# Kernel optimization log

Hardware: AMD Instinct MI355X
Metric: run time of the kernel (lower is better)

The kernel has to match this reference:

```python
"""Two-layer hybrid decoder trunk with adaLN conditioning.

Layer 0 (even): one combined input projection feeds two parallel head groups:
  A = short gated convolution  y_a = Bg * conv3(Cg * xa)   (8 channel groups x 128)
  B = chunked causal spatial-gating MLP  y_b = u * (tril(W_s) norm(v) + b)  (8 head groups x 128, chunks of 128)
  each branch is multiplied by its own SiLU gate path, then concatenated -> one output projection.
Layer 1 (odd): stick-breaking attention (16 heads x 64, QK-norm, no positional encoding,
  strictly causal), multiplied by a SiLU gate path -> output projection.
Every layer: x += gate(c) * mixer(RMSNorm(x) * (1 + scale(c)) + shift(c)).

Inputs:  x (BATCH, SEQ, D_MODEL) f32, c (BATCH, D_MODEL) f32, plus weights.
Output:  (BATCH, SEQ, D_MODEL).
"""
import jax, jax.numpy as jnp
from jax import lax

D_MODEL = 1024
BATCH = 2
SEQ = 8192
DEPTH = 2

D_A = D_MODEL
CONV_W = 3
D_B = D_MODEL
DH_B = 128
G_B = D_B // DH_B
CHUNK = 128
D_C = D_MODEL
DH_C = 64
H_C = D_C // DH_C
QBLK = 128

IN_AB = 4 * D_A + 3 * D_B
IN_C = 4 * D_C
N_EVEN = (DEPTH + 1) // 2
N_ODD = DEPTH // 2
EPS = 1e-6


def rms_norm(x, g):
    xf = x.astype(jnp.float32)
    y = xf * lax.rsqrt(jnp.mean(xf * xf, axis=-1, keepdims=True) + EPS)
    return (y * g.astype(jnp.float32)).astype(x.dtype)


def conv_sgmlp_mixer(h, w_in, conv_w, sg_norm, sg_w, sg_b, w_out):
    """Parallel head groups A (short gated conv) and B (chunked spatial gating)."""
    bsz, s, _ = h.shape
    proj = h @ w_in
    cuts = [D_A, 2 * D_A, 3 * D_A, 4 * D_A, 4 * D_A + D_B, 4 * D_A + 2 * D_B]
    a_b, a_c, a_x, a_z, b_u, b_v, b_z = jnp.split(proj, cuts, axis=-1)
    conv = lax.conv_general_dilated(
        a_c * a_x, conv_w[:, None, :].astype(h.dtype), window_strides=(1,),
        padding=[(CONV_W - 1, 0)], dimension_numbers=('NWC', 'WIO', 'NWC'),
        feature_group_count=D_A)
    y_a = a_b * conv * jax.nn.silu(a_z)
    nc = s // CHUNK
    v = rms_norm(b_v.reshape(bsz, nc, CHUNK, G_B, DH_B), sg_norm)
    mask = jnp.tril(jnp.ones((CHUNK, CHUNK), dtype=bool))
    w_s = jnp.where(mask[None], sg_w, 0.0)
    sgate = jnp.einsum('gts,bcsgd->bctgd', w_s, v) + sg_b.T[:, :, None]
    y_b = b_u * sgate.reshape(bsz, s, D_B) * jax.nn.silu(b_z)
    return jnp.concatenate([y_a, y_b], axis=-1) @ w_out


def stick_breaking_attention(q, k, v):
    """q, k, v: (B, S, H, dh). A[t,s] = beta_ts * prod_{s<j<t}(1 - beta_tj), s < t."""
    bsz, s, h, dh = q.shape
    nb = s // QBLK
    qf = q.astype(jnp.float32) * (dh ** -0.5)
    kf = k.astype(jnp.float32)
    vf = v.astype(jnp.float32)
    q_blocks = qf.reshape(bsz, nb, QBLK, h, dh).transpose(1, 0, 2, 3, 4)
    key_pos = jnp.arange(s)

    def block(args):
        qb, i = args
        qpos = i * QBLK + jnp.arange(QBLK)
        z = jnp.einsum('bthd,bshd->bhts', qb, kf)
        causal = key_pos[None, :] < qpos[:, None]
        log_beta = jax.nn.log_sigmoid(z)
        log_1mb = jnp.where(causal, log_beta - z, 0.0)
        suffix = lax.cumsum(log_1mb, axis=3, reverse=True) - log_1mb
        w = jnp.where(causal, jnp.exp(log_beta + suffix), 0.0)
        return jnp.einsum('bhts,bshd->bthd', w, vf)

    out = lax.map(block, (q_blocks, jnp.arange(nb)))
    return out.transpose(1, 0, 2, 3, 4).reshape(bsz, s, h, dh).astype(q.dtype)


def stick_breaking_mixer(h, w_in, q_norm, k_norm, w_out):
    bsz, s, _ = h.shape
    q, k, v, z = jnp.split(h @ w_in, 4, axis=-1)
    q = rms_norm(q.reshape(bsz, s, H_C, DH_C), q_norm)
    k = rms_norm(k.reshape(bsz, s, H_C, DH_C), k_norm)
    v = v.reshape(bsz, s, H_C, DH_C)
    o = stick_breaking_attention(q, k, v).reshape(bsz, s, D_C)
    return (o * jax.nn.silu(z)) @ w_out


def setup_inputs(seed: int = 0) -> dict:
    key = jax.random.key(seed)
    ks = jax.random.split(key, 16)

    def nrm(k, shape, scale):
        return jax.random.normal(k, shape, jnp.float32) * scale

    return {
        "x": nrm(ks[0], (BATCH, SEQ, D_MODEL), 1.0),
        "c": nrm(ks[1], (BATCH, D_MODEL), 1.0),
        "ln_g": 1.0 + nrm(ks[2], (DEPTH, D_MODEL), 0.1),
        "ada_w": nrm(ks[3], (DEPTH, D_MODEL, 3 * D_MODEL), D_MODEL ** -0.5),
        "ada_b": nrm(ks[4], (DEPTH, 3 * D_MODEL), 0.1),
        "w_in_ab": nrm(ks[5], (N_EVEN, D_MODEL, IN_AB), D_MODEL ** -0.5),
        "conv_w": nrm(ks[6], (N_EVEN, CONV_W, D_A), CONV_W ** -0.5),
        "sg_norm": 1.0 + nrm(ks[7], (N_EVEN, G_B, DH_B), 0.1),
        "sg_w": nrm(ks[8], (N_EVEN, G_B, CHUNK, CHUNK), CHUNK ** -0.5),
        "sg_b": 1.0 + nrm(ks[9], (N_EVEN, G_B, CHUNK), 0.1),
        "w_out_ab": nrm(ks[10], (N_EVEN, D_A + D_B, D_MODEL), (D_A + D_B) ** -0.5),
        "w_in_c": nrm(ks[11], (N_ODD, D_MODEL, IN_C), D_MODEL ** -0.5),
        "q_norm": 1.0 + nrm(ks[12], (N_ODD, DH_C), 0.1),
        "k_norm": 1.0 + nrm(ks[13], (N_ODD, DH_C), 0.1),
        "w_out_c": nrm(ks[14], (N_ODD, D_C, D_MODEL), D_C ** -0.5),
    }


def reference(x, c, ln_g, ada_w, ada_b, w_in_ab, conv_w, sg_norm, sg_w, sg_b,
              w_out_ab, w_in_c, q_norm, k_norm, w_out_c):
    c_act = jax.nn.silu(c)
    for l in range(DEPTH):
        mod = c_act @ ada_w[l] + ada_b[l]
        shift, scale, gate = jnp.split(mod, 3, axis=-1)
        h = rms_norm(x, ln_g[l]) * (1.0 + scale[:, None, :]) + shift[:, None, :]
        i = l // 2
        if l % 2 == 0:
            out = conv_sgmlp_mixer(h, w_in_ab[i], conv_w[i], sg_norm[i], sg_w[i],
                                   sg_b[i], w_out_ab[i])
        else:
            out = stick_breaking_mixer(h, w_in_c[i], q_norm[i], k_norm[i], w_out_c[i])
        x = x + gate[:, None, :] * out
    return x
```

## Files before the change

### kernel.hip

```cpp
#include <hip/hip_runtime.h>
#include <hip/hip_cooperative_groups.h>
#include <cstdio>
#include <cstdint>
namespace cg = cooperative_groups;

#ifndef MK_MULTI
#define MK_MULTI 0
#endif

#define LAS __attribute__((address_space(3)))
typedef unsigned short bf16_t;
typedef short bf16x8 __attribute__((ext_vector_type(8)));
typedef float f32x4 __attribute__((ext_vector_type(4)));
typedef float f32x16 __attribute__((ext_vector_type(16)));
typedef unsigned u32x4 __attribute__((ext_vector_type(4)));
typedef unsigned u32x2 __attribute__((ext_vector_type(2)));

constexpr int BATCH = 2, SEQ = 8192, D = 1024, M = BATCH * SEQ;
constexpr int IN_AB = 7168, IN_C = 4096;
constexpr float EPS = 1e-6f;
constexpr int NWAVES = 8, NTHR = 512;
constexpr float LOG2E = 1.4426950408889634f;

constexpr size_t MiB = 1u << 20;
// ... 237 lines not shown
#pragma unroll
                for (int n = 0; n < 2; ++n) s4[bj][n] = *(const f32x4*)(sw + bt * 4096 + 3072 + col0 + bj * HALF + 4 * n);
#pragma unroll
            for (int ai = 0; ai < 2; ++ai)
#pragma unroll
                for (int m = 0; m < 4; ++m) { bf16_t* rowp = Q + 2 * (size_t)M * D + (size_t)(row0 + ai * HALF + m * 16) * D + col0;
#pragma unroll
                    for (int bj = 0; bj < 2; ++bj) { f32x4 v0 = acc[ai][bj][m][0] * rs[ai][m] + s4[bj][0], v1 = acc[ai][bj][m][1] * rs[ai][m] + s4[bj][1];
#pragma unroll
                        for (int j = 0; j < 4; ++j) { v0[j] = silu_f(v0[j]); v1[j] = silu_f(v1[j]); }
                        u32x4 w; w.x = cvt_pk_bf16(v0[0], v0[1]); w.y = cvt_pk_bf16(v0[2], v0[3]); w.z = cvt_pk_bf16(v1[0], v1[1]); w.w = cvt_pk_bf16(v1[2], v1[3]);
                        *(u32x4*)(rowp + bj * HALF) = w; } }
        } else {
            const bool isq = u.pn < 4; bf16_t* O = Q + (size_t)(u.pn >> 2) * ((size_t)M * D); const float* nw = qn; if (!isq) nw = kn; const float sc = isq ? (LOG2E * 0.125f) : 1.0f;
            const int col0 = (u.pn & 3) * BM + 64 * wc + 8 * fq;
            f32x4 w4[2][2], s4[2][2];
#pragma unroll
            for (int bj = 0; bj < 2; ++bj)
#pragma unroll
                for (int n = 0; n < 2; ++n) { w4[bj][n] = *(const f32x4*)(nw + 32 * bj + 8 * fq + 4 * n); s4[bj][n] = *(const f32x4*)(sw + bt * 4096 + (u.pn >> 2) * 1024 + col0 + 32 * bj + 4 * n); }
#pragma unroll
            for (int ai = 0; ai < 2; ++ai)
#pragma unroll
                for (int m = 0; m < 4; ++m) {
                    f32x4 v[2][2]; float ss = 0.f;
#pragma unroll
                    for (int bj = 0; bj < 2; ++bj)
#pragma unroll
                        for (int n = 0; n < 2; ++n) { v[bj][n] = acc[ai][bj][m][n] * rs[ai][m] + s4[bj][n]; const f32x4 t = v[bj][n]; ss += (t[0] * t[0] + t[1] * t[1]) + (t[2] * t[2] + t[3] * t[3]); }
                    ss += __shfl_xor(ss, 16); ss += __shfl_xor(ss, 32);
                    const float rq = __builtin_amdgcn_rsqf(ss * (1.0f / 64.0f) + EPS) * sc;
                    bf16_t* rowp = O + (size_t)(row0 + ai * HALF + m * 16) * D + col0;
#pragma unroll
                    for (int bj = 0; bj < 2; ++bj) { const f32x4 v0 = v[bj][0] * rq * w4[bj][0], v1 = v[bj][1] * rq * w4[bj][1];
                        u32x4 w; w.x = cvt_pk_bf16(v0[0], v0[1]); w.y = cvt_pk_bf16(v0[2], v0[3]); w.z = cvt_pk_bf16(v1[0], v1[1]); w.w = cvt_pk_bf16(v1[2], v1[3]);
                        *(u32x4*)(rowp + 32 * bj) = w; } }
        }
    }
};
template <bool STATS> struct EpiRes {
    static constexpr bool PERM = true;
    const void* base; void* out; const float* gate; const float* lng; const float* scale; bf16_t* xm; float* ssq;
    __device__ __forceinline__ void operator()(const f32x4 (&acc)[2][2][4][2], const Unit& u, int wr, int wc, int fr, int fq) const {
        const int row0 = u.pm * BM + wr * 64 + fr, col0 = u.pn * BM + wc * 32 + 8 * fq, bt = (u.pm * BM) / SEQ;
        f32x4 gv[2][2], mv[2][2];
#pragma unroll
        for (int bj = 0; bj < 2; ++bj)
#pragma unroll
            for (int n = 0; n < 2; ++n) { gv[bj][n] = *(const f32x4*)(gate + bt * 3072 + col0 + bj * HALF + 4 * n);
                if (STATS) mv[bj][n] = *(const f32x4*)(lng + col0 + bj * HALF + 4 * n) * (*(const f32x4*)(scale + bt * 3072 + col0 + bj * HALF + 4 * n) + 1.0f); }
        constexpr int MB = STATS ? 2 : 4;
#pragma unroll
        for (int ai = 0; ai < 2; ++ai)
#pragma unroll
        for (int mb = 0; mb < 4; mb += MB) {
            f32x4 bf[MB][2][2]; u32x4 bh[MB][2];
#pragma unroll
            for (int mm = 0; mm < MB; ++mm) { const size_t off = (size_t)(row0 + ai * HALF + (mb + mm) * 16) * D + col0;
#pragma unroll
                for (int bj = 0; bj < 2; ++bj) {
                    if (STATS) { bf[mm][bj][0] = *(const f32x4*)((const float*)base + off + bj * HALF); bf[mm][bj][1] = *(const f32x4*)((const float*)base + off + bj * HALF + 4); }
                    else bh[mm][bj] = *(const u32x4*)((const bf16_t*)base + off + bj * HALF); } }
#pragma unroll
            for (int mm = 0; mm < MB; ++mm) { const int m = mb + mm; const int row = row0 + ai * HALF + m * 16; const size_t off = (size_t)row * D + col0; float ss = 0.f;
#pragma unroll
                for (int bj = 0; bj < 2; ++bj) { f32x4 b0, b1;
                    if (STATS) { b0 = bf[mm][bj][0]; b1 = bf[mm][bj][1]; }
                    else { const u32x4 t = bh[mm][bj]; b0 = (f32x4){bf_lo(t.x), bf_hi(t.x), bf_lo(t.y), bf_hi(t.y)}; b1 = (f32x4){bf_lo(t.z), bf_hi(t.z), bf_lo(t.w), bf_hi(t.w)}; }
                    const f32x4 o0 = b0 + gv[bj][0] * acc[ai][bj][m][0], o1 = b1 + gv[bj][1] * acc[ai][bj][m][1];
                    if (STATS) { u32x4 w; w.x = cvt_pk_bf16(o0[0], o0[1]); w.y = cvt_pk_bf16(o0[2], o0[3]); w.z = cvt_pk_bf16(o1[0], o1[1]); w.w = cvt_pk_bf16(o1[2], o1[3]);
                        *(u32x4*)((bf16_t*)out + off + bj * HALF) = w;
                        ss += (o0[0] * o0[0] + o0[1] * o0[1]) + (o0[2] * o0[2] + o0[3] * o0[3]) + (o1[0] * o1[0] + o1[1] * o1[1]) + (o1[2] * o1[2] + o1[3] * o1[3]);
                        const f32x4 x0 = o0 * mv[bj][0], x1 = o1 * mv[bj][1];
                        u32x4 w2; w2.x = cvt_pk_bf16(x0[0], x0[1]); w2.y = cvt_pk_bf16(x0[2], x0[3]); w2.z = cvt_pk_bf16(x1[0], x1[1]); w2.w = cvt_pk_bf16(x1[2], x1[3]);
                        *(u32x4*)(xm + off + bj * HALF) = w2; }
                    else { *(f32x4*)((float*)out + off + bj * HALF) = o0; *(f32x4*)((float*)out + off + bj * HALF + 4) = o1; } }
                if (STATS) { ss += __shfl_xor(ss, 16); ss += __shfl_xor(ss, 32); if (fq == 0) ssq[(size_t)row * 16 + u.pn * 4 + wc] = ss; } }
        }
    }
};
}

#define XB_TMO      128
#define XB_XCNT(j)  (256  + 64 * (j))
#define XB_XSUB(j)  (1280 + 64 * (j))
#define XB_XGEN(j)  (2304 + 64 * (j))
#define XB_TOP      3328
#define XB_TOPGEN   3392
#define XCD_BAR_WORDS 3456
#define XB_SPIN_CAP (1u << 18)
__device__ __forceinline__ unsigned xb_ld(unsigned* p)              { return __hip_atomic_load(p, __ATOMIC_RELAXED, __HIP_MEMORY_SCOPE_AGENT); }
__device__ __forceinline__ unsigned xb_add(unsigned* p, unsigned v) { return __hip_atomic_fetch_add(p, v, __ATOMIC_RELAXED, __HIP_MEMORY_SCOPE_AGENT); }
__device__ __forceinline__ unsigned xb_xcc_id() { return (unsigned)__builtin_amdgcn_s_getreg((3 << 11) | 20) & 0xFu; }
#define XB_SPIN(cond, bar) do { unsigned _sp = 0; while (cond) { __builtin_amdgcn_s_sleep(1); \
    if ((++_sp & 255u) == 0u) { if (xb_ld(&(bar)[XB_TMO])) break; if (_sp > XB_SPIN_CAP) { atomicAdd(&(bar)[XB_TMO], 1u); break; } } } } while (0)
struct XcdBarrier { unsigned* bar; unsigned x; volatile LAS unsigned* st; };
__device__ __forceinline__ XcdBarrier xcd_barrier_post(unsigned* bar, volatile LAS unsigned* st) {
    XcdBarrier b; b.bar = bar; b.x = xb_xcc_id(); b.st = st;
    if (threadIdx.x == 0) (void)xb_add(&bar[XB_XCNT(b.x)], 1u);
    return b;
}
__device__ __forceinline__ void xcd_barrier_complete(unsigned* bar, unsigned x, unsigned& nloc, unsigned& nx) {
    const unsigned G = gridDim.x * gridDim.y * gridDim.z;
    unsigned sum, cnt, mine, sp = 0u;
    for (;;) {
        sum = 0u; cnt = 0u; mine = 0u;
#pragma unroll
        for (unsigned j = 0; j < 16; ++j) { const unsigned c = xb_ld(&bar[XB_XCNT(j)]); sum += c; cnt += (c > 0u) ? 1u : 0u; mine = (j == x) ? c : mine; }
        if (sum == G) break;
        __builtin_amdgcn_s_sleep(1);
        if ((++sp & 255u) == 0u) { if (xb_ld(&bar[XB_TMO])) break; if (sp > XB_SPIN_CAP) { atomicAdd(&bar[XB_TMO], 1u); break; } }
    }
    nloc = mine > 0u ? mine : 1u; nx = cnt > 0u ? cnt : 1u;
}
__device__ __forceinline__ void xcd_barrier(const XcdBarrier& b) {
    asm volatile("s_waitcnt vmcnt(0)" ::: "memory");
    __syncthreads();
    if (threadIdx.x == 0) {
        unsigned* bar = b.bar;
        __builtin_amdgcn_s_waitcnt(0);
        unsigned nloc = b.st[0], nx = b.st[1];
        if (nloc == 0u) { xcd_barrier_complete(bar, b.x, nloc, nx); b.st[0] = nloc; b.st[1] = nx; }
        const unsigned old = xb_add(&bar[XB_XSUB(b.x)], 1u);
        const unsigned gen = old / nloc;
        if (old + 1u == (gen + 1u) * nloc) {
            __builtin_amdgcn_fence(__ATOMIC_RELEASE, "agent");
            asm volatile("s_waitcnt vmcnt(0)" ::: "memory");
            const unsigned og = xb_add(&bar[XB_TOP], 1u);
            const unsigned tg = og / nx;
            if (og + 1u == (tg + 1u) * nx) xb_add(&bar[XB_TOPGEN], 1u);
            else XB_SPIN(xb_ld(&bar[XB_TOPGEN]) == tg, bar);
            __builtin_amdgcn_fence(__ATOMIC_ACQUIRE, "agent");
            xb_add(&bar[XB_XGEN(b.x)], 1u);
            asm volatile("s_waitcnt vmcnt(0)" ::: "memory");
        } else {
            XB_SPIN(xb_ld(&bar[XB_XGEN(b.x)]) == gen, bar);
            __builtin_amdgcn_fence(__ATOMIC_ACQUIRE, "agent");
            asm volatile("s_waitcnt vmcnt(0)" ::: "memory");
        }
    }
    __syncthreads();
}

struct Args {
    const float *x, *c, *ln_g, *ada_w, *ada_b, *w_in_ab, *conv_w, *sg_norm, *sg_w, *sg_b, *w_out_ab, *w_in_c, *q_norm, *k_norm, *w_out_c;
    float* out; unsigned char* ws; int ph_lo, ph_hi;
};

__device__ __forceinline__ int ab_row(int c) {
    const int seg = c >> 10, cc = c & 1023, t = cc >> 7, r = cc & 127;
    switch (seg) {
        case 1: return 256 * t + r;
        case 2: return 256 * t + 128 + r;
        case 0: return 256 * (8 + t) + r;
        case 3: return 256 * (8 + t) + 128 + r;
        case 4: return 256 * (16 + t) + r;
        case 6: return 256 * (16 + t) + 128 + r;
        default: return 256 * 24 + cc;
    }
}
__device__ __forceinline__ int c_row(int c) {
    const int seg = c >> 10, cc = c & 1023;
    if (seg == 2) return 3072 + cc;
    if (seg == 3) return 2048 + cc;
    const int tile = cc >> 8, ct = cc & 255, hh = ct >> 6, bj = (ct >> 5) & 1, i = ct & 31;
    return seg * 1024 + tile * 256 + 128 * bj + 32 * hh + i;
}
template <int MODE>
__device__ __forceinline__ void p0_transpose_item(const float* W, int K, int N, bf16_t* WT, LAS float* scr, int item, int lane) {
    const int nblk = N / 32, kb = item / nblk, nb = item % nblk, k0 = 64 * kb, n0 = 32 * nb;
    const int rb = MODE == 1 ? ab_row(n0) : (MODE == 2 ? c_row(n0) : n0);
#pragma unroll 8
    for (int i = 0; i < 32; ++i) { const int kk = 2 * i + (lane >> 5); scr[kk * 33 + (lane & 31)] = W[(size_t)(k0 + kk) * N + n0 + (lane & 31)]; }
    asm volatile("s_waitcnt lgkmcnt(0)" ::: "memory");
    const int c = lane & 7;
#pragma unroll
    for (int j = 0; j < 4; ++j) { const int n = (lane >> 3) + 8 * j; const LAS float* s = scr + (8 * c) * 33 + n;
        u32x4 o; o.x = cvt_pk_bf16(s[0 * 33], s[1 * 33]); o.y = cvt_pk_bf16(s[2 * 33], s[3 * 33]); o.z = cvt_pk_bf16(s[4 * 33], s[5 * 33]); o.w = cvt_pk_bf16(s[6 * 33], s[7 * 33]);
        *(u32x4*)(WT + (size_t)(rb + n) * K + k0 + 8 * c) = o; }
    asm volatile("s_waitcnt lgkmcnt(0)" ::: "memory");
}

__device__ __forceinline__ float wave_sum(float v) {
#pragma unroll
    for (int o = 1; o < 64; o <<= 1) v += __shfl_xor(v, o);
    return v;
}
__device__ __forceinline__ void rms_phase(const float* X, const float* g, const float* mod  , bf16_t* H, int gw, int NGW, int lane) {
    for (int b = 0; b < BATCH; ++b) {
        f32x4 mul[4], sh[4];
#pragma unroll
        for (int j = 0; j < 4; ++j) { const int col = 4 * lane + 256 * j; const f32x4 gg = *(const f32x4*)(g + col), sc = *(const f32x4*)(mod + b * 3072 + 1024 + col);
            sh[j] = *(const f32x4*)(mod + b * 3072 + col); mul[j] = gg * (sc + 1.0f); }
#pragma unroll 4
        for (int r = gw; r < SEQ; r += NGW) {
            const size_t m = (size_t)b * SEQ + r;
            const f32x4* xr = (const f32x4*)(X + m * D) + lane;
            f32x4 v[4]; float s = 0.f;
#pragma unroll
            for (int j = 0; j < 4; ++j) { v[j] = xr[64 * j]; s += (v[j].x * v[j].x + v[j].y * v[j].y) + (v[j].z * v[j].z + v[j].w * v[j].w); }
            const float rstd = __builtin_amdgcn_rsqf(wave_sum(s) * (1.f / D) + EPS);
            u32x2* o8 = (u32x2*)(H + m * D) + lane;
#pragma unroll
            for (int j = 0; j < 4; ++j) { const f32x4 o = v[j] * rstd * mul[j] + sh[j]; u32x2 w; w.x = cvt_pk_bf16(o.x, o.y); w.y = cvt_pk_bf16(o.z, o.w); o8[64 * j] = w; }
        }
    }
}

__device__ __forceinline__ void mixer_phase(LAS unsigned char* lds, const bf16_t* U, const bf16_t* Gt, const bf16_t* UZ, const bf16_t* V, const float* conv_w, const float* sg_norm,
                                            const bf16_t* WTR, const float* sg_b, bf16_t* Y, int vcu, int G) {
    const int tid = threadIdx.x, lane = tid & 63, w = __builtin_amdgcn_readfirstlane(tid >> 6), fr = lane & 15, fq = lane >> 4;
    constexpr int PT = 136;
    LAS bf16_t* VNT = (LAS bf16_t*)lds;
    LAS bf16_t* WL = (LAS bf16_t*)(lds + 128 * PT * 2);
    LAS float* SG = (LAS float*)(lds + 2 * 128 * PT * 2);
    int g_staged = -1;
    const int c8 = tid & 15, rg = tid >> 4;
    const int s = tid >> 2, qd = tid & 3;
    for (int unit = vcu; unit < BATCH * 64 * 8; unit += G) {
        const int g = unit & 7, cch = (unit >> 3) & 63, b = unit >> 9; const size_t r0 = (size_t)b * SEQ + cch * 128;
        const int ch = 128 * g + 8 * c8; const size_t row = r0 + 4 * rg;
        u32x4 ur[6], gv[4], vv[4], uz[4];
        const bool halo0 = (cch == 0 && rg == 0);
#pragma unroll
        for (int i = 0; i < 4; ++i) vv[i] = *(const u32x4*)(V + (r0 + s) * D + 128 * g + 32 * qd + 8 * i);
#pragma unroll
        for (int i = 0; i < 6; ++i) { if (i < 2 && halo0) ur[i] = (u32x4){0u, 0u, 0u, 0u}; else ur[i] = *(const u32x4*)(U + (row + i - 2) * D + ch); }
#pragma unroll
        for (int i = 0; i < 4; ++i) gv[i] = *(const u32x4*)(Gt + (row + i) * D + ch);
#pragma unroll
        for (int i = 0; i < 4; ++i) uz[i] = *(const u32x4*)(UZ + (r0 + s) * D + 128 * g + 32 * qd + 8 * i);
        if (g != g_staged) {
            __syncthreads();
            const bf16_t* wp = WTR + ((size_t)g * 128 + s) * 128 + 32 * qd;
#pragma unroll
            for (int i = 0; i < 4; ++i) *(LAS u32x4*)(WL + s * PT + 32 * qd + 8 * i) = *(const u32x4*)(wp + 8 * i);
            g_staged = g;
        }
        { float v[32]; float ss = 0.f;
#pragma unroll
          for (int i = 0; i < 4; ++i)
#pragma unroll
              for (int p = 0; p < 4; ++p) { v[8 * i + 2 * p] = bf_lo(vv[i][p]); v[8 * i + 2 * p + 1] = bf_hi(vv[i][p]); }
#pragma unroll
          for (int i = 0; i < 32; ++i) ss += v[i] * v[i];
          ss += __shfl_xor(ss, 1); ss += __shfl_xor(ss, 2);
          const float rs = __builtin_amdgcn_rsqf(ss * (1.0f / 128.0f) + EPS);
          const float* nw = sg_norm + g * 128 + 32 * qd;
#pragma unroll
          for (int i = 0; i < 32; i += 2) { const unsigned pk = cvt_pk_bf16(v[i] * rs * nw[i], v[i + 1] * rs * nw[i + 1]);
              VNT[(32 * qd + i) * PT + s] = (bf16_t)(pk & 0xffffu); VNT[(32 * qd + i + 1) * PT + s] = (bf16_t)(pk >> 16); }
        }
        { float cw[3][8];
#pragma unroll
          for (int k = 0; k < 3; ++k) { const f32x4 a = *(const f32x4*)(conv_w + k * D + ch), bq = *(const f32x4*)(conv_w + k * D + ch + 4);
              cw[k][0] = a.x; cw[k][1] = a.y; cw[k][2] = a.z; cw[k][3] = a.w; cw[k][4] = bq.x; cw[k][5] = bq.y; cw[k][6] = bq.z; cw[k][7] = bq.w; }
#pragma unroll
          for (int i = 0; i < 4; ++i) { float o[8];
#pragma unroll
              for (int p = 0; p < 4; ++p) { const unsigned u0 = ur[i][p], u1 = ur[i + 1][p], u2 = ur[i + 2][p];
                  o[2 * p] = bf_lo(gv[i][p]) * (cw[0][2 * p] * bf_lo(u0) + cw[1][2 * p] * bf_lo(u1) + cw[2][2 * p] * bf_lo(u2));
                  o[2 * p + 1] = bf_hi(gv[i][p]) * (cw[0][2 * p + 1] * bf_hi(u0) + cw[1][2 * p + 1] * bf_hi(u1) + cw[2][2 * p + 1] * bf_hi(u2)); }
              u32x4 wv; wv.x = cvt_pk_bf16(o[0], o[1]); wv.y = cvt_pk_bf16(o[2], o[3]); wv.z = cvt_pk_bf16(o[4], o[5]); wv.w = cvt_pk_bf16(o[6], o[7]);
              *(u32x4*)(Y + (row + i) * 2048 + ch) = wv; }
        }
        __syncthreads();
        f32x4 acc[8];
#pragma unroll
        for (int tt = 0; tt < 8; ++tt) acc[tt] = (f32x4){0.f, 0.f, 0.f, 0.f};
#pragma unroll
        for (int ks = 0; ks < 4; ++ks) { const bf16x8 a = *(const LAS bf16x8*)(VNT + (16 * w + fr) * PT + 32 * ks + 8 * fq);
#pragma unroll
            for (int tt = 2 * ks; tt < 8; ++tt) { const bf16x8 bw = *(const LAS bf16x8*)(WL + (16 * tt + fr) * PT + 32 * ks + 8 * fq);
                acc[tt] = __builtin_amdgcn_mfma_f32_16x16x32_bf16(a, bw, acc[tt], 0, 0, 0); } }
#pragma unroll
        for (int tt = 0; tt < 8; ++tt) { const int t = 16 * tt + fr; const float bb = sg_b[g * 128 + t];
            *(LAS f32x4*)(SG + t * 132 + 16 * w + 4 * fq) = acc[tt] + bb; }
        __syncthreads();
        { bf16_t* yp = Y + (r0 + s) * 2048 + 1024 + 128 * g + 32 * qd;
#pragma unroll
          for (int i = 0; i < 4; ++i) { const f32x4 s0 = *(const LAS f32x4*)(SG + s * 132 + 32 * qd + 8 * i), s1 = *(const LAS f32x4*)(SG + s * 132 + 32 * qd + 8 * i + 4);
              u32x4 wv; wv.x = cvt_pk_bf16(bf_lo(uz[i].x) * s0.x, bf_hi(uz[i].x) * s0.y); wv.y = cvt_pk_bf16(bf_lo(uz[i].y) * s0.z, bf_hi(uz[i].y) * s0.w);
              wv.z = cvt_pk_bf16(bf_lo(uz[i].z) * s1.x, bf_hi(uz[i].z) * s1.y); wv.w = cvt_pk_bf16(bf_lo(uz[i].w) * s1.z, bf_hi(uz[i].w) * s1.w);
              *(u32x4*)(yp + 8 * i) = wv; }
        }
    }
    __syncthreads();
}

__device__ __forceinline__ int crow(int i, int hi) { return (i & 3) + 8 * (i >> 2) + 4 * hi; }
__device__ __forceinline__ void attn_load_k(bf16x8 (&kf)[4], bool in_lds, LAS unsigned char* KL, int kl0, const bf16_t* kg, int ql, int hi) {
    if (in_lds) { const int r = kl0 + ql; LAS unsigned char* rp = KL + r * 128; const int sw = (r >> 1) & 7;
#pragma unroll
        for (int kk = 0; kk < 4; ++kk) kf[kk] = *(const LAS bf16x8*)(rp + (((2 * kk + hi) ^ sw) << 4));
    } else {
#pragma unroll
        for (int kk = 0; kk < 4; ++kk) kf[kk] = *(const bf16x8*)(kg + 16 * kk);
    }
}
__device__ __forceinline__ void attn_phase(LAS unsigned char* lds, const bf16_t* Q, const bf16_t* Kb, const bf16_t* VT, const bf16_t* Zs, bf16_t* OZ, int vcu, int G) {
    const int tid = threadIdx.x, lane = tid & 63, w = __builtin_amdgcn_readfirstlane(tid >> 6), ql = lane & 31, hi = lane >> 5;
    constexpr float STOP = 5.421010862427522e-20f;
    LAS unsigned char* KL = lds;
    LAS unsigned char* VL = lds + 65536;
    constexpr int NU = BATCH * 16 * (SEQ / 256);
    u32x4 sk[8], sv[8];
#define ATT_DECODE(u_, h_, rb_, q0b_, kw0_, nk_) const int h_ = ((u_) >> 5) & 15; const size_t rb_ = (size_t)((u_) >> 9) * SEQ; const int q0b_ = 256 * ((u_) & 31), kw0_ = q0b_ >= 256 ? q0b_ - 256 : 0, nk_ = q0b_ + 256 - kw0_;
#define ATT_LOAD_STAGE(u_) do { ATT_DECODE(u_, h__, rb__, q0b__, kw0__, nk__) \
        _Pragma("unroll") for (int i = 0; i < 8; ++i) { const int idx = tid + NTHR * i, r = idx >> 3, c = idx & 7; if (r < nk__) sk[i] = *(const u32x4*)(Kb + (rb__ + kw0__ + r) * D + h__ * 64 + 8 * c); } \
        _Pragma("unroll") for (int i = 0; i < 8; ++i) { const int idx = tid + NTHR * i, d = idx >> 6, ch = idx & 63; if (8 * ch < nk__) sv[i] = *(const u32x4*)(VT + (size_t)(h__ * 64 + d) * M + rb__ + kw0__ + 8 * ch); } } while (0)
    if (vcu < NU) ATT_LOAD_STAGE(vcu);
    for (int unit = vcu; unit < NU; unit += G) {
        ATT_DECODE(unit, h, rowbase, q0b, kw0, nk)
        const int qblk = unit & 31;
        const int qb = 8 * qblk + w, q0 = 32 * qb;
        bf16x8 qf[4];
        { const bf16_t* qp = Q + (rowbase + q0 + ql) * D + h * 64 + 8 * hi;
#pragma unroll
          for (int kk = 0; kk < 4; ++kk) qf[kk] = *(const bf16x8*)(qp + 16 * kk); }
        u32x2 zz[8];
        { const bf16_t* zp = Zs + (rowbase + q0 + ql) * D + h * 64 + 4 * hi;
#pragma unroll
          for (int g4 = 0; g4 < 4; ++g4) { zz[g4] = *(const u32x2*)(zp + 8 * g4); zz[4 + g4] = *(const u32x2*)(zp + 32 + 8 * g4); } }
#pragma unroll
        for (int i = 0; i < 8; ++i) { const int idx = tid + NTHR * i, r = idx >> 3, c = idx & 7;
            if (r < nk) *(LAS u32x4*)(KL + r * 128 + ((c ^ ((r >> 1) & 7)) << 4)) = sk[i]; }
#pragma unroll
        for (int i = 0; i < 8; ++i) { const int idx = tid + NTHR * i, d = idx >> 6, ch = idx & 63;
            if (8 * ch < nk) { u32x4 v = sv[i]; const int gp = (2 * ch) ^ (d & 31);
                if (d & 1) { const u32x4 t = v; v.x = t.z; v.y = t.w; v.z = t.x; v.w = t.y; }
                *(LAS u32x4*)(VL + d * 1024 + ((gp & ~1) << 3)) = v; } }
        __syncthreads();
        if (unit + G < NU) ATT_LOAD_STAGE(unit + G);
        f32x16 o0, o1;
#pragma unroll
        for (int i = 0; i < 16; ++i) { o0[i] = 0.f; o1[i] = 0.f; }
        float carry = 1.f;
        for (int kt = qb; kt >= 0; --kt) {
            const int key0 = 32 * kt; const bool in_lds = key0 >= kw0;
            u32x2 vf[2][2][2];
            if (in_lds) { const int g0 = ((key0 - kw0) >> 2) + hi;
#pragma unroll
                for (int dh = 0; dh < 2; ++dh) { LAS unsigned char* rp = VL + (32 * dh + ql) * 1024;
#pragma unroll
                    for (int s = 0; s < 2; ++s) { vf[dh][s][0] = *(const LAS u32x2*)(rp + (((g0 + 4 * s) ^ ql) << 3)); vf[dh][s][1] = *(const LAS u32x2*)(rp + (((g0 + 4 * s + 2) ^ ql) << 3)); } }
            } else { const bf16_t* vp = VT + (size_t)(h * 64 + ql) * M + rowbase + key0 + 4 * hi;
#pragma unroll
                for (int dh = 0; dh < 2; ++dh)
#pragma unroll
                    for (int s = 0; s < 2; ++s) { vf[dh][s][0] = *(const u32x2*)(vp + (size_t)dh * 32 * M + 16 * s); vf[dh][s][1] = *(const u32x2*)(vp + (size_t)dh * 32 * M + 16 * s + 8); } }
            bf16x8 kf[4];
            attn_load_k(kf, in_lds, KL, key0 - kw0, Kb + (rowbase + key0 + ql) * D + h * 64 + 8 * hi, ql, hi);
            f32x16 S;
#pragma unroll
            for (int i = 0; i < 16; ++i) S[i] = 0.f;
#pragma unroll
            for (int kk = 0; kk < 4; ++kk) S = __builtin_amdgcn_mfma_f32_32x32x16_bf16(kf[kk], qf[kk], S, 0, 0, 0);
            float be[16], om[16];
            const bool diag = (kt == qb);
#pragma unroll
            for (int i = 0; i < 16; ++i) { const float zc = __builtin_fmaxf(S[i], -126.0f); const float E = fast_exp2(-zc); float bv = fast_rcp(1.0f + E); float ov = E * bv;
                if (diag) { const bool valid = crow(i, hi) < ql; bv = valid ? bv : 0.f; ov = valid ? ov : 1.f; }
                be[i] = bv; om[i] = ov; }
            float gs[4], pg[4];
#pragma unroll
            for (int gi = 0; gi < 4; ++gi) { gs[gi] = (om[4 * gi] * om[4 * gi + 1]) * (om[4 * gi + 2] * om[4 * gi + 3]); pg[gi] = __shfl_xor(gs[gi], 32); }
            float run = carry; float wv[16];
#pragma unroll
            for (int gi = 3; gi >= 0; --gi) { const float base = hi == 0 ? run * pg[gi] : run;
                const float s3 = base, s2 = s3 * om[4 * gi + 3], s1 = s2 * om[4 * gi + 2], s0 = s1 * om[4 * gi + 1];
                wv[4 * gi + 3] = be[4 * gi + 3] * s3; wv[4 * gi + 2] = be[4 * gi + 2] * s2; wv[4 * gi + 1] = be[4 * gi + 1] * s1; wv[4 * gi] = be[4 * gi] * s0;
                run *= gs[gi] * pg[gi]; }
            carry = run;
#pragma unroll
            for (int s = 0; s < 2; ++s) { u32x4 pk; pk.x = cvt_pk_bf16(wv[8 * s], wv[8 * s + 1]); pk.y = cvt_pk_bf16(wv[8 * s + 2], wv[8 * s + 3]); pk.z = cvt_pk_bf16(wv[8 * s + 4], wv[8 * s + 5]); pk.w = cvt_pk_bf16(wv[8 * s + 6], wv[8 * s + 7]);
                const bf16x8 pf = __builtin_bit_cast(bf16x8, pk);
                { u32x4 a; a.x = vf[0][s][0].x; a.y = vf[0][s][0].y; a.z = vf[0][s][1].x; a.w = vf[0][s][1].y; o0 = __builtin_amdgcn_mfma_f32_32x32x16_bf16(__builtin_bit_cast(bf16x8, a), pf, o0, 0, 0, 0); }
                { u32x4 a; a.x = vf[1][s][0].x; a.y = vf[1][s][0].y; a.z = vf[1][s][1].x; a.w = vf[1][s][1].y; o1 = __builtin_amdgcn_mfma_f32_32x32x16_bf16(__builtin_bit_cast(bf16x8, a), pf, o1, 0, 0, 0); } }
            if (__all(carry < STOP)) break;
        }
        bf16_t* op = OZ + (rowbase + q0 + ql) * D + h * 64 + 4 * hi;
#pragma unroll
        for (int g4 = 0; g4 < 4; ++g4) {
            { const u32x2 z2 = zz[g4]; u32x2 wo; wo.x = cvt_pk_bf16(o0[4 * g4] * bf_lo(z2.x), o0[4 * g4 + 1] * bf_hi(z2.x)); wo.y = cvt_pk_bf16(o0[4 * g4 + 2] * bf_lo(z2.y), o0[4 * g4 + 3] * bf_hi(z2.y)); *(u32x2*)(op + 8 * g4) = wo; }
            { const u32x2 z2 = zz[4 + g4]; u32x2 wo; wo.x = cvt_pk_bf16(o1[4 * g4] * bf_lo(z2.x), o1[4 * g4 + 1] * bf_hi(z2.x)); wo.y = cvt_pk_bf16(o1[4 * g4 + 2] * bf_lo(z2.y), o1[4 * g4 + 3] * bf_hi(z2.y)); *(u32x2*)(op + 32 + 8 * g4) = wo; }
        }
        __syncthreads();
    }
#undef ATT_DECODE
#undef ATT_LOAD_STAGE
}

constexpr int N_PHASES = 9;
__global__ void __launch_bounds__(NTHR, 2) hybrid_fwd(Args a) {
    extern __shared__ __attribute__((aligned(16))) unsigned char lds_raw[];
    LAS unsigned char* lds = (LAS unsigned char*)lds_raw;
    const int tid = threadIdx.x, lane = tid & 63, wave = __builtin_amdgcn_readfirstlane(tid >> 6);
    const int G = gridDim.x, bx = blockIdx.x;
    const int vcu = (G % 8 == 0) ? (bx % 8) * (G / 8) + bx / 8 : bx;
    const int gw = vcu * NWAVES + wave, NGW = G * NWAVES;
    unsigned char* ws = a.ws;
    float* MOD = (float*)(ws + WS_MOD); float* SWp = (float*)(ws + WS_SW); float* SSQ = (float*)(ws + WS_SSQ);
    bf16_t* WAB = (bf16_t*)(ws + WS_WAB); bf16_t* WOAB = (bf16_t*)(ws + WS_WOAB); bf16_t* WC = (bf16_t*)(ws + WS_WC); bf16_t* WOC = (bf16_t*)(ws + WS_WOC);
    bf16_t* H0 = (bf16_t*)(ws + WS_H0); bf16_t* Y = (bf16_t*)(ws + WS_Y);
    bf16_t* Ub = (bf16_t*)(ws + WS_U); bf16_t* Gb = (bf16_t*)(ws + WS_G); bf16_t* UZb = (bf16_t*)(ws + WS_UZ); bf16_t* Vb = (bf16_t*)(ws + WS_V);
    bf16_t* X1 = (bf16_t*)(ws + WS_X1); bf16_t* H1 = (bf16_t*)(ws + WS_H1);
    bf16_t* Qb = (bf16_t*)(ws + WS_Q); bf16_t* Kb = (bf16_t*)(ws + WS_K); bf16_t* Zb = (bf16_t*)(ws + WS_Z); bf16_t* VTb = (bf16_t*)(ws + WS_VT); bf16_t* OZb = (bf16_t*)(ws + WS_OZ);
    const int lo = a.ph_lo, hi = a.ph_hi;
#define IN(k) (lo <= (k) && (k) < hi)
    volatile LAS unsigned* bst = (volatile LAS unsigned*)(lds + LDS_BYTES - 64);
    if (tid < 4) bst[tid] = 0u;
    __syncthreads();
    XcdBarrier xbar; xbar.bar = (unsigned*)(ws + WS_CTL); xbar.x = 0; xbar.st = bst;
    if (hi - lo > 1) xbar = xcd_barrier_post((unsigned*)(ws + WS_CTL), bst);
#define SEAM(k) do { if (IN(k) && IN((k) + 1)) xcd_barrier(xbar); } while (0)

    if (IN(0)) {
        for (int task = bx; task < 192; task += G) {
            LAS float* sc_l = (LAS float*)lds; LAS float* red = sc_l + 2048;
            for (int i = tid; i < BATCH * D; i += NTHR) { const float v = a.c[i]; sc_l[i] = v / (1.0f + __expf(-v)); }
            __syncthreads();
            const int l = task / 96, n0 = (task % 96) * 32, kc = wave * 2 + (lane >> 5), n = n0 + (lane & 31);
            const float* W = a.ada_w + (size_t)l * D * 3072 + (size_t)(kc * 64) * 3072 + n;
            float a0 = 0.f, a1 = 0.f;
#pragma unroll
            for (int k = 0; k < 64; ++k) { const float wv = W[(size_t)k * 3072]; a0 += sc_l[kc * 64 + k] * wv; a1 += sc_l[D + kc * 64 + k] * wv; }
            red[(kc * 2 + 0) * 32 + (lane & 31)] = a0; red[(kc * 2 + 1) * 32 + (lane & 31)] = a1;
            __syncthreads();
            if (tid < 64) { const int b = tid >> 5, nn = tid & 31; float s = 0.f;
#pragma unroll
                for (int k = 0; k < 16; ++k) s += red[(k * 2 + b) * 32 + nn];
                MOD[(l * 2 + b) * 3072 + n0 + nn] = s + a.ada_b[l * 3072 + n0 + nn]; }
            __syncthreads();
        }
        for (int i = gw * 64 + lane; i < 8 * 128 * 128 / 8; i += NGW * 64) {
            const int e0 = 8 * i, t = (e0 >> 7) & 127, s0 = e0 & 127; const f32x4 p = *(const f32x4*)(a.sg_w + e0), q = *(const f32x4*)(a.sg_w + e0 + 4);
            float e[8] = {p.x, p.y, p.z, p.w, q.x, q.y, q.z, q.w};
#pragma unroll
            for (int k = 0; k < 8; ++k) if (s0 + k > t) e[k] = 0.f;
            u32x4 wv; wv.x = cvt_pk_bf16(e[0], e[1]); wv.y = cvt_pk_bf16(e[2], e[3]); wv.z = cvt_pk_bf16(e[4], e[5]); wv.w = cvt_pk_bf16(e[6], e[7]);
            *(u32x4*)((bf16_t*)(ws + WS_WTR) + e0) = wv; }
        LAS float* scr = (LAS float*)(lds + wave * 16384);
        constexpr int I_AB = (D / 64) * (IN_AB / 32), I_OAB = (2048 / 64) * (D / 32), I_C = (D / 64) * (IN_C / 32), I_OC = (D / 64) * (D / 32);
        for (int it = gw; it < I_AB + I_OAB + I_C + I_OC; it += NGW) {
            int r = it;
            if (r < I_AB) { p0_transpose_item<1>(a.w_in_ab, D, IN_AB, WAB, scr, r, lane); continue; } r -= I_AB;
            if (r < I_OAB) { p0_transpose_item<0>(a.w_out_ab, 2048, D, WOAB, scr, r, lane); continue; } r -= I_OAB;
            if (r < I_C) { p0_transpose_item<2>(a.w_in_c, D, IN_C, WC, scr, r, lane); continue; } r -= I_C;
            p0_transpose_item<0>(a.w_out_c, D, D, WOC, scr, r, lane);
        }
    }
    SEAM(0);
    if (IN(1)) {
        rms_phase(a.x, a.ln_g, MOD, H0, gw, NGW, lane);
        for (int task = bx; task < IN_C / 16; task += G) {
            LAS float* red = (LAS float*)lds; const int kc = tid >> 4, col = tid & 15, n = 16 * task + col;
            const float* W = a.w_in_c + (size_t)(32 * kc) * IN_C + n; const float* s0 = MOD + 2 * 3072 + 32 * kc; const float* s1 = s0 + 3072;
            float a0 = 0.f, a1 = 0.f;
#pragma unroll
            for (int k = 0; k < 32; ++k) { const float wv = W[(size_t)k * IN_C]; a0 += s0[k] * wv; a1 += s1[k] * wv; }
            red[(kc * 2 + 0) * 16 + col] = a0; red[(kc * 2 + 1) * 16 + col] = a1;
            __syncthreads();
            if (tid < 32) { const int b = tid >> 4, cc = tid & 15; float sum = 0.f;
#pragma unroll
                for (int k = 0; k < 32; ++k) sum += red[(k * 2 + b) * 16 + cc];
                SWp[b * 4096 + 16 * task + cc] = sum; }
            __syncthreads();
        }
    }
    SEAM(1);
    if (IN(2)) { pg8::Sched2 S; S.init(H0, WAB, M, IN_AB, nullptr, nullptr, 0, 0, D, G, bx);
        pg8::EpiP1 E{Ub}; pg8::gemm_phase<pg8::EpiP1, true, true>(lds, S, E); }
    SEAM(2);
    if (IN(3)) mixer_phase(lds, Ub, Gb, UZb, Vb, a.conv_w, a.sg_norm, (const bf16_t*)(ws + WS_WTR), a.sg_b, Y, vcu, G);
    SEAM(3);
    if (IN(4)) { pg8::Sched2 S; S.init(Y, WOAB, M, D, nullptr, nullptr, 0, 0, 2048, G, bx);
        pg8::EpiRes<true> E{a.x, X1, MOD + 2048, a.ln_g + D, MOD + 2 * 3072 + 1024, H1, SSQ}; pg8::gemm_phase<pg8::EpiRes<true>, true, true>(lds, S, E); }
    if (IN(4) && IN(6)) xcd_barrier(xbar);
    if (IN(6)) { pg8::Sched2 S; S.init(H1, WC, M, 3072, WC + (size_t)3072 * D, H1, D, M, D, G, bx);
        pg8::EpiP5 E{Qb, VTb, a.q_norm, a.k_norm, SSQ, SWp}; pg8::gemm_phase<pg8::EpiP5, true, true>(lds, S, E); }
    SEAM(6);
    if (IN(7)) attn_phase(lds, Qb, Kb, VTb, Zb, OZb, vcu, G);
    SEAM(7);
    if (IN(8)) { pg8::Sched2 S; S.init(OZb, WOC, M, D, nullptr, nullptr, 0, 0, D, G, bx);
        pg8::EpiRes<false> E{X1, a.out, MOD + 2 * 3072 + 2048, nullptr, nullptr, nullptr, nullptr}; pg8::gemm_phase<pg8::EpiRes<false>, true, true>(lds, S, E); }
#undef IN
#undef SEAM
}

extern "C" void kernel_launch(void* const* d_in, const int* in_sizes, int n_in, void* d_out, int out_size, void* d_ws, size_t ws_size, hipStream_t stream) {
    static int grid = 0;
    if (grid == 0) {
        if (n_in != 15 || in_sizes[0] != M * D || out_size != M * D || ws_size < WS_END) { fprintf(stderr, "kernel_launch: unexpected problem geometry (n_in %d, ws %zu)\n", n_in, ws_size); grid = -1; return; }
        int dev = 0, cus = 0, per_cu = 0;
        (void)hipGetDevice(&dev); (void)hipDeviceGetAttribute(&cus, hipDeviceAttributeMultiprocessorCount, dev);
        if (hipFuncSetAttribute((const void*)hybrid_fwd, hipFuncAttributeMaxDynamicSharedMemorySize, LDS_BYTES) != hipSuccess) { fprintf(stderr, "kernel_launch: hipFuncSetAttribute failed\n"); grid = -1; return; }
        if (hipOccupancyMaxActiveBlocksPerMultiprocessor(&per_cu, (const void*)hybrid_fwd, NTHR, LDS_BYTES) != hipSuccess || per_cu < 1) { fprintf(stderr, "kernel_launch: occupancy query says %d\n", per_cu); per_cu = 1; }
        (void)hipGetLastError();
        grid = cus * per_cu;
    }
    if (grid < 0) return;
    Args a{};
    a.x = (const float*)d_in[0]; a.c = (const float*)d_in[1]; a.ln_g = (const float*)d_in[2]; a.ada_w = (const float*)d_in[3]; a.ada_b = (const float*)d_in[4];
    a.w_in_ab = (const float*)d_in[5]; a.conv_w = (const float*)d_in[6]; a.sg_norm = (const float*)d_in[7]; a.sg_w = (const float*)d_in[8]; a.sg_b = (const float*)d_in[9];
    a.w_out_ab = (const float*)d_in[10]; a.w_in_c = (const float*)d_in[11]; a.q_norm = (const float*)d_in[12]; a.k_norm = (const float*)d_in[13]; a.w_out_c = (const float*)d_in[14];
    a.out = (float*)d_out; a.ws = (unsigned char*)d_ws;
#if MK_MULTI
    for (int p = 0; p < N_PHASES; ++p) { a.ph_lo = p; a.ph_hi = p + 1; hipLaunchKernelGGL(hybrid_fwd, dim3(grid), dim3(NTHR), LDS_BYTES, stream, a); }
#else
    a.ph_lo = 0; a.ph_hi = N_PHASES;
    (void)hipMemsetAsync((char*)d_ws + WS_CTL, 0, CTL_ZERO_BYTES, stream);
    void* args[] = {&a};
    hipError_t e = hipLaunchCooperativeKernel((const void*)hybrid_fwd, dim3(grid), dim3(NTHR), args, LDS_BYTES, stream);
    if (e != hipSuccess) fprintf(stderr, "kernel_launch: cooperative launch failed: %s (grid %d)\n", hipGetErrorString(e), grid);
#endif
}
```

Measured before the change: 603.9 us.

## Shrink attention LDS window, split tile loop, and read pre-transposed bf16 weights

The attention phase now stages a 384-key window (128 keys before the query block) in LDS instead of 512. It drops the per-element bounds checks and always prefetches the next unit unconditionally. The key-tile loop is split into an LDS-only part and a global-only part so the in_lds branch leaves the inner loop. The phase-1 scale-times-weight reduction now reads the already-transposed bf16 WC weights one row per wave with a wave_sum, replacing strided fp32 column loads and the block-wide LDS reduction. The risks are more global fallback loads for keys outside the smaller window and bf16 rounding in that reduction.

```diff
diff --git a/kernel.hip b/kernel.hip
--- a/kernel.hip
+++ b/kernel.hip
@@ -563,16 +563,16 @@
     const int tid = threadIdx.x, lane = tid & 63, w = __builtin_amdgcn_readfirstlane(tid >> 6), ql = lane & 31, hi = lane >> 5;
     constexpr float STOP = 5.421010862427522e-20f;
     LAS unsigned char* KL = lds;
-    LAS unsigned char* VL = lds + 65536;
+    LAS unsigned char* VL = lds + 49152;
     constexpr int NU = BATCH * 16 * (SEQ / 256);
-    u32x4 sk[8], sv[8];
-#define ATT_DECODE(u_, h_, rb_, q0b_, kw0_, nk_) const int h_ = ((u_) >> 5) & 15; const size_t rb_ = (size_t)((u_) >> 9) * SEQ; const int q0b_ = 256 * ((u_) & 31), kw0_ = q0b_ >= 256 ? q0b_ - 256 : 0, nk_ = q0b_ + 256 - kw0_;
-#define ATT_LOAD_STAGE(u_) do { ATT_DECODE(u_, h__, rb__, q0b__, kw0__, nk__) \
-        _Pragma("unroll") for (int i = 0; i < 8; ++i) { const int idx = tid + NTHR * i, r = idx >> 3, c = idx & 7; if (r < nk__) sk[i] = *(const u32x4*)(Kb + (rb__ + kw0__ + r) * D + h__ * 64 + 8 * c); } \
-        _Pragma("unroll") for (int i = 0; i < 8; ++i) { const int idx = tid + NTHR * i, d = idx >> 6, ch = idx & 63; if (8 * ch < nk__) sv[i] = *(const u32x4*)(VT + (size_t)(h__ * 64 + d) * M + rb__ + kw0__ + 8 * ch); } } while (0)
+    u32x4 sk[6], sv[6];
+#define ATT_DECODE(u_, h_, rb_, q0b_, kw0_) const int h_ = ((u_) >> 5) & 15; const size_t rb_ = (size_t)((u_) >> 9) * SEQ; const int q0b_ = 256 * ((u_) & 31), kw0_ = q0b_ >= 128 ? q0b_ - 128 : 0;
+#define ATT_LOAD_STAGE(u_) do { ATT_DECODE(u_, h__, rb__, q0b__, kw0__) \
+        _Pragma("unroll") for (int i = 0; i < 6; ++i) { const int idx = tid + NTHR * i, r = idx >> 3, c = idx & 7; sk[i] = *(const u32x4*)(Kb + (rb__ + kw0__ + r) * D + h__ * 64 + 8 * c); } \
+        _Pragma("unroll") for (int i = 0; i < 6; ++i) { const int idx = tid + NTHR * i, d = idx / 48, ch = idx % 48; sv[i] = *(const u32x4*)(VT + (size_t)(h__ * 64 + d) * M + rb__ + kw0__ + 8 * ch); } } while (0)
     if (vcu < NU) ATT_LOAD_STAGE(vcu);
     for (int unit = vcu; unit < NU; unit += G) {
-        ATT_DECODE(unit, h, rowbase, q0b, kw0, nk)
+        ATT_DECODE(unit, h, rowbase, q0b, kw0)
         const int qblk = unit & 31;
         const int qb = 8 * qblk + w, q0 = 32 * qb;
         bf16x8 qf[4];
@@ -583,63 +583,71 @@
         { const bf16_t* zp = Zs + (rowbase + q0 + ql) * D + h * 64 + 4 * hi;
 #pragma unroll
           for (int g4 = 0; g4 < 4; ++g4) { zz[g4] = *(const u32x2*)(zp + 8 * g4); zz[4 + g4] = *(const u32x2*)(zp + 32 + 8 * g4); } }
-#pragma unroll
-        for (int i = 0; i < 8; ++i) { const int idx = tid + NTHR * i, r = idx >> 3, c = idx & 7;
-            if (r < nk) *(LAS u32x4*)(KL + r * 128 + ((c ^ ((r >> 1) & 7)) << 4)) = sk[i]; }
-#pragma unroll
-        for (int i = 0; i < 8; ++i) { const int idx = tid + NTHR * i, d = idx >> 6, ch = idx & 63;
-            if (8 * ch < nk) { u32x4 v = sv[i]; const int gp = (2 * ch) ^ (d & 31);
+        asm volatile("" ::: "memory");
+#pragma unroll
+        for (int i = 0; i < 6; ++i) { const int idx = tid + NTHR * i, r = idx >> 3, c = idx & 7;
+            *(LAS u32x4*)(KL + r * 128 + ((c ^ ((r >> 1) & 7)) << 4)) = sk[i]; }
+#pragma unroll
+        for (int i = 0; i < 6; ++i) { const int idx = tid + NTHR * i, d = idx / 48, ch = idx % 48;
+            { u32x4 v = sv[i]; const int gp = (2 * ch) ^ (d & 31);
                 if (d & 1) { const u32x4 t = v; v.x = t.z; v.y = t.w; v.z = t.x; v.w = t.y; }
-                *(LAS u32x4*)(VL + d * 1024 + ((gp & ~1) << 3)) = v; } }
+                *(LAS u32x4*)(VL + d * 768 + ((gp & ~1) << 3)) = v; } }
         __syncthreads();
-        if (unit + G < NU) ATT_LOAD_STAGE(unit + G);
+        { const int nu_ = unit + G < NU ? unit + G : unit; ATT_LOAD_STAGE(nu_); }
         f32x16 o0, o1;
 #pragma unroll
         for (int i = 0; i < 16; ++i) { o0[i] = 0.f; o1[i] = 0.f; }
         float carry = 1.f;
-        for (int kt = qb; kt >= 0; --kt) {
-            const int key0 = 32 * kt; const bool in_lds = key0 >= kw0;
-            u32x2 vf[2][2][2];
-            if (in_lds) { const int g0 = ((key0 - kw0) >> 2) + hi;
-#pragma unroll
-                for (int dh = 0; dh < 2; ++dh) { LAS unsigned char* rp = VL + (32 * dh + ql) * 1024;
-#pragma unroll
-                    for (int s = 0; s < 2; ++s) { vf[dh][s][0] = *(const LAS u32x2*)(rp + (((g0 + 4 * s) ^ ql) << 3)); vf[dh][s][1] = *(const LAS u32x2*)(rp + (((g0 + 4 * s + 2) ^ ql) << 3)); } }
-            } else { const bf16_t* vp = VT + (size_t)(h * 64 + ql) * M + rowbase + key0 + 4 * hi;
-#pragma unroll
-                for (int dh = 0; dh < 2; ++dh)
-#pragma unroll
-                    for (int s = 0; s < 2; ++s) { vf[dh][s][0] = *(const u32x2*)(vp + (size_t)dh * 32 * M + 16 * s); vf[dh][s][1] = *(const u32x2*)(vp + (size_t)dh * 32 * M + 16 * s + 8); } }
-            bf16x8 kf[4];
-            attn_load_k(kf, in_lds, KL, key0 - kw0, Kb + (rowbase + key0 + ql) * D + h * 64 + 8 * hi, ql, hi);
-            f32x16 S;
-#pragma unroll
-            for (int i = 0; i < 16; ++i) S[i] = 0.f;
-#pragma unroll
-            for (int kk = 0; kk < 4; ++kk) S = __builtin_amdgcn_mfma_f32_32x32x16_bf16(kf[kk], qf[kk], S, 0, 0, 0);
-            float be[16], om[16];
-            const bool diag = (kt == qb);
-#pragma unroll
-            for (int i = 0; i < 16; ++i) { const float zc = __builtin_fmaxf(S[i], -126.0f); const float E = fast_exp2(-zc); float bv = fast_rcp(1.0f + E); float ov = E * bv;
-                if (diag) { const bool valid = crow(i, hi) < ql; bv = valid ? bv : 0.f; ov = valid ? ov : 1.f; }
-                be[i] = bv; om[i] = ov; }
-            float gs[4], pg[4];
-#pragma unroll
-            for (int gi = 0; gi < 4; ++gi) { gs[gi] = (om[4 * gi] * om[4 * gi + 1]) * (om[4 * gi + 2] * om[4 * gi + 3]); pg[gi] = __shfl_xor(gs[gi], 32); }
-            float run = carry; float wv[16];
-#pragma unroll
-            for (int gi = 3; gi >= 0; --gi) { const float base = hi == 0 ? run * pg[gi] : run;
-                const float s3 = base, s2 = s3 * om[4 * gi + 3], s1 = s2 * om[4 * gi + 2], s0 = s1 * om[4 * gi + 1];
-                wv[4 * gi + 3] = be[4 * gi + 3] * s3; wv[4 * gi + 2] = be[4 * gi + 2] * s2; wv[4 * gi + 1] = be[4 * gi + 1] * s1; wv[4 * gi] = be[4 * gi] * s0;
-                run *= gs[gi] * pg[gi]; }
-            carry = run;
-#pragma unroll
-            for (int s = 0; s < 2; ++s) { u32x4 pk; pk.x = cvt_pk_bf16(wv[8 * s], wv[8 * s + 1]); pk.y = cvt_pk_bf16(wv[8 * s + 2], wv[8 * s + 3]); pk.z = cvt_pk_bf16(wv[8 * s + 4], wv[8 * s + 5]); pk.w = cvt_pk_bf16(wv[8 * s + 6], wv[8 * s + 7]);
-                const bf16x8 pf = __builtin_bit_cast(bf16x8, pk);
-                { u32x4 a; a.x = vf[0][s][0].x; a.y = vf[0][s][0].y; a.z = vf[0][s][1].x; a.w = vf[0][s][1].y; o0 = __builtin_amdgcn_mfma_f32_32x32x16_bf16(__builtin_bit_cast(bf16x8, a), pf, o0, 0, 0, 0); }
-                { u32x4 a; a.x = vf[1][s][0].x; a.y = vf[1][s][0].y; a.z = vf[1][s][1].x; a.w = vf[1][s][1].y; o1 = __builtin_amdgcn_mfma_f32_32x32x16_bf16(__builtin_bit_cast(bf16x8, a), pf, o1, 0, 0, 0); } }
+#define ATT_TILE(IN_LDS_) { const int key0 = 32 * kt; \
+            u32x2 vf[2][2][2]; \
+            if (IN_LDS_) { const int g0 = ((key0 - kw0) >> 2) + hi; \
+_Pragma("unroll") \
+                for (int dh = 0; dh < 2; ++dh) { LAS unsigned char* rp = VL + (32 * dh + ql) * 768; \
+_Pragma("unroll") \
+                    for (int s = 0; s < 2; ++s) { vf[dh][s][0] = *(const LAS u32x2*)(rp + (((g0 + 4 * s) ^ ql) << 3)); vf[dh][s][1] = *(const LAS u32x2*)(rp + (((g0 + 4 * s + 2) ^ ql) << 3)); } } \
+            } else { const bf16_t* vp = VT + (size_t)(h * 64 + ql) * M + rowbase + key0 + 4 * hi; \
+_Pragma("unroll") \
+                for (int dh = 0; dh < 2; ++dh) \
+_Pragma("unroll") \
+                    for (int s = 0; s < 2; ++s) { vf[dh][s][0] = *(const u32x2*)(vp + (size_t)dh * 32 * M + 16 * s); vf[dh][s][1] = *(const u32x2*)(vp + (size_t)dh * 32 * M + 16 * s + 8); } } \
+            bf16x8 kf[4]; \
+            attn_load_k(kf, IN_LDS_, KL, key0 - kw0, Kb + (rowbase + key0 + ql) * D + h * 64 + 8 * hi, ql, hi); \
+            f32x16 S; \
+_Pragma("unroll") \
+            for (int i = 0; i < 16; ++i) S[i] = 0.f; \
+_Pragma("unroll") \
+            for (int kk = 0; kk < 4; ++kk) S = __builtin_amdgcn_mfma_f32_32x32x16_bf16(kf[kk], qf[kk], S, 0, 0, 0); \
+            float be[16], om[16]; \
+            const bool diag = (kt == qb); \
+_Pragma("unroll") \
+            for (int i = 0; i < 16; ++i) { const float zc = __builtin_fmaxf(S[i], -126.0f); const float E = fast_exp2(-zc); float bv = fast_rcp(1.0f + E); float ov = E * bv; \
+                if (diag) { const bool valid = crow(i, hi) < ql; bv = valid ? bv : 0.f; ov = valid ? ov : 1.f; } \
+                be[i] = bv; om[i] = ov; } \
+            float gs[4], pg[4]; \
+_Pragma("unroll") \
+            for (int gi = 0; gi < 4; ++gi) { gs[gi] = (om[4 * gi] * om[4 * gi + 1]) * (om[4 * gi + 2] * om[4 * gi + 3]); pg[gi] = __shfl_xor(gs[gi], 32); } \
+            float run = carry; float wv[16]; \
+_Pragma("unroll") \
+            for (int gi = 3; gi >= 0; --gi) { const float base = hi == 0 ? run * pg[gi] : run; \
+                const float s3 = base, s2 = s3 * om[4 * gi + 3], s1 = s2 * om[4 * gi + 2], s0 = s1 * om[4 * gi + 1]; \
+                wv[4 * gi + 3] = be[4 * gi + 3] * s3; wv[4 * gi + 2] = be[4 * gi + 2] * s2; wv[4 * gi + 1] = be[4 * gi + 1] * s1; wv[4 * gi] = be[4 * gi] * s0; \
+                run *= gs[gi] * pg[gi]; } \
+            carry = run; \
+_Pragma("unroll") \
+            for (int s = 0; s < 2; ++s) { u32x4 pk; pk.x = cvt_pk_bf16(wv[8 * s], wv[8 * s + 1]); pk.y = cvt_pk_bf16(wv[8 * s + 2], wv[8 * s + 3]); pk.z = cvt_pk_bf16(wv[8 * s + 4], wv[8 * s + 5]); pk.w = cvt_pk_bf16(wv[8 * s + 6], wv[8 * s + 7]); \
+                const bf16x8 pf = __builtin_bit_cast(bf16x8, pk); \
+                { u32x4 a; a.x = vf[0][s][0].x; a.y = vf[0][s][0].y; a.z = vf[0][s][1].x; a.w = vf[0][s][1].y; o0 = __builtin_amdgcn_mfma_f32_32x32x16_bf16(__builtin_bit_cast(bf16x8, a), pf, o0, 0, 0, 0); } \
+                { u32x4 a; a.x = vf[1][s][0].x; a.y = vf[1][s][0].y; a.z = vf[1][s][1].x; a.w = vf[1][s][1].y; o1 = __builtin_amdgcn_mfma_f32_32x32x16_bf16(__builtin_bit_cast(bf16x8, a), pf, o1, 0, 0, 0); } } }
+        int kt = qb; bool done = false;
+        for (; kt >= 0 && 32 * kt >= kw0; --kt) {
+            ATT_TILE(true)
+            if (__all(carry < STOP)) { done = true; break; }
+        }
+        if (!done) for (; kt >= 0; --kt) {
+            ATT_TILE(false)
             if (__all(carry < STOP)) break;
         }
+#undef ATT_TILE
         bf16_t* op = OZ + (rowbase + q0 + ql) * D + h * 64 + 4 * hi;
 #pragma unroll
         for (int g4 = 0; g4 < 4; ++g4) {
@@ -714,20 +722,20 @@
     SEAM(0);
     if (IN(1)) {
         rms_phase(a.x, a.ln_g, MOD, H0, gw, NGW, lane);
-        for (int task = bx; task < IN_C / 16; task += G) {
-            LAS float* red = (LAS float*)lds; const int kc = tid >> 4, col = tid & 15, n = 16 * task + col;
-            const float* W = a.w_in_c + (size_t)(32 * kc) * IN_C + n; const float* s0 = MOD + 2 * 3072 + 32 * kc; const float* s1 = s0 + 3072;
-            float a0 = 0.f, a1 = 0.f;
-#pragma unroll
-            for (int k = 0; k < 32; ++k) { const float wv = W[(size_t)k * IN_C]; a0 += s0[k] * wv; a1 += s1[k] * wv; }
-            red[(kc * 2 + 0) * 16 + col] = a0; red[(kc * 2 + 1) * 16 + col] = a1;
-            __syncthreads();
-            if (tid < 32) { const int b = tid >> 4, cc = tid & 15; float sum = 0.f;
-#pragma unroll
-                for (int k = 0; k < 32; ++k) sum += red[(k * 2 + b) * 16 + cc];
-                SWp[b * 4096 + 16 * task + cc] = sum; }
-            __syncthreads();
-        }
+        { f32x4 s0[2][2], s1[2][2];
+#pragma unroll
+          for (int c = 0; c < 2; ++c)
+#pragma unroll
+              for (int q = 0; q < 2; ++q) { s0[c][q] = *(const f32x4*)(MOD + 2 * 3072 + 512 * c + 8 * lane + 4 * q); s1[c][q] = *(const f32x4*)(MOD + 3 * 3072 + 512 * c + 8 * lane + 4 * q); }
+          for (int n = gw; n < IN_C; n += NGW) {
+              const bf16_t* wr_ = WC + (size_t)c_row(n) * D + 8 * lane; float a0 = 0.f, a1 = 0.f;
+#pragma unroll
+              for (int c = 0; c < 2; ++c) { const u32x4 t = *(const u32x4*)(wr_ + 512 * c);
+                  const f32x4 w0 = (f32x4){bf_lo(t.x), bf_hi(t.x), bf_lo(t.y), bf_hi(t.y)}, w1 = (f32x4){bf_lo(t.z), bf_hi(t.z), bf_lo(t.w), bf_hi(t.w)};
+                  const f32x4 p0 = w0 * s0[c][0] + w1 * s0[c][1], p1 = w0 * s1[c][0] + w1 * s1[c][1];
+                  a0 += (p0[0] + p0[1]) + (p0[2] + p0[3]); a1 += (p1[0] + p1[1]) + (p1[2] + p1[3]); }
+              a0 = wave_sum(a0); a1 = wave_sum(a1);
+              if (lane == 0) { SWp[n] = a0; SWp[4096 + n] = a1; } } }
     }
     SEAM(1);
     if (IN(2)) { pg8::Sched2 S; S.init(H0, WAB, M, IN_AB, nullptr, nullptr, 0, 0, D, G, bx);
```

Result: no change. 598.2 us (-1.0%).
